# Optimization experiments

Hardware: AMD Instinct MI355X
Metric: run time of the kernel (lower is better)

Reference implementation:

```python
import math
import jax, jax.numpy as jnp
from jax import lax


D_MODEL = 1024
BATCH = 4
SEQ = 4096
DEPTH = 1
DEC_BATCH = 128
DEC_SEQ = 1
PAST_LEN = 8192

HEAD_DIM = 64
MIX_WIDTH = D_MODEL
N_HEADS_A = MIX_WIDTH // 2 // HEAD_DIM
N_HEADS_B = MIX_WIDTH // 2 // HEAD_DIM
N_KV_B = N_HEADS_B // 4
GQA_GROUP = N_HEADS_B // N_KV_B
A_PATTERNS = ((128, 1), (512, 4), (2048, 16))
A_WINDOW_MAX = 2048
B_WINDOW = 128
BLK = 128
D_FF = 2816
NUM_BUCKETS = 32
MAX_DISTANCE = 2048
N_HEADS_TOTAL = N_HEADS_A + N_HEADS_B
ALPHA = (2 * DEPTH) ** 0.25
BETA = (8 * DEPTH) ** -0.25
LN_EPS = 1e-5
NEG = -1e30
SCALE = HEAD_DIM ** -0.5
PROJ_COLS = 3 * N_HEADS_A * HEAD_DIM + N_HEADS_B * HEAD_DIM + 2 * N_KV_B * HEAD_DIM


def t5_bucket(n):
    max_exact = NUM_BUCKETS // 2
    nf = jnp.maximum(n, 1).astype(jnp.float32)
    large = max_exact + (jnp.log(nf / max_exact) / math.log(MAX_DISTANCE / max_exact)
                         * (NUM_BUCKETS - max_exact)).astype(jnp.int32)
    return jnp.where(n < max_exact, n, jnp.minimum(large, NUM_BUCKETS - 1))


def layer_norm(x, g, b):
    xf = x.astype(jnp.float32)
    mu = jnp.mean(xf, -1, keepdims=True)
    var = jnp.mean(jnp.square(xf - mu), -1, keepdims=True)
    return ((xf - mu) * lax.rsqrt(var + LN_EPS) * g + b).astype(x.dtype)


def swiglu(h, wg, wu, wd):
    return (jax.nn.silu(h @ wg) * (h @ wu)) @ wd


def softmax_parts(s, sink):
    m = jnp.max(s, -1, keepdims=True)
    if sink is not None:
        m = jnp.maximum(m, sink)
    p = jnp.exp(s - m)
    den = jnp.sum(p, -1, keepdims=True)
    if sink is not None:
        den = den + jnp.exp(sink - m)
    return p, den, m


def banded_attn(q, k, v, bias_heads, step, win_units, sink):
    N, L, Hk, G, hd = q.shape
    nb = L // BLK
    qb = q.reshape(N, nb, BLK, Hk, G, hd)
    kb = k.reshape(N, nb, BLK, Hk, hd)
    vb = v.reshape(N, nb, BLK, Hk, hd)
    pad = ((0, 0), (1, 0), (0, 0), (0, 0), (0, 0))
    kk = jnp.concatenate([jnp.pad(kb, pad)[:, :-1], kb], axis=2)
    vv = jnp.concatenate([jnp.pad(vb, pad)[:, :-1], vb], axis=2)
    dist = jnp.arange(BLK)[:, None] + BLK - jnp.arange(2 * BLK)[None, :]
    valid = (dist >= 0) & (dist <= win_units)
    bias = bias_heads[t5_bucket(jnp.maximum(dist, 0) * step)].astype(jnp.float32)
    bias = jnp.where(valid[..., None], bias, NEG)
    bias = bias.transpose(2, 0, 1).reshape(Hk, G, BLK, 2 * BLK)
    first = (jnp.arange(nb)[:, None] == 0) & (jnp.arange(2 * BLK)[None, :] < BLK)
    s = jnp.einsum('nbqhgd,nbkhd->nbhgqk', qb, kk).astype(jnp.float32) * SCALE + bias
    s = jnp.where(first[None, :, None, None, None, :], NEG, s)
    sink_b = None if sink is None else sink.astype(jnp.float32).reshape(1, 1, Hk, G, 1, 1)
    p, den, m = softmax_parts(s, sink_b)
    o = jnp.einsum('nbhgqk,nbkhd->nbqhgd', p, vv.astype(jnp.float32))
    o = o / den[..., 0].transpose(0, 1, 4, 2, 3)[..., None]
    lse = (m + jnp.log(den))[..., 0].transpose(0, 1, 4, 2, 3)
    return o.reshape(N, L, Hk, G, hd), lse.reshape(N, L, Hk, G)


def gathered_attn(q, kfull, vfull, base, bias_heads, step, win_units, sink):
    N, T, Hk, G, hd = q.shape
    i = jnp.arange(win_units + 1)
    idx = base + jnp.arange(T)[:, None] - step * i[None, :]
    valid = idx >= 0
    idxc = jnp.maximum(idx, 0)
    kg = kfull[:, idxc]
    vg = vfull[:, idxc]
    bias = bias_heads[t5_bucket(i * step)].astype(jnp.float32).T.reshape(Hk, G, win_units + 1)
    s = jnp.einsum('nthgd,ntkhd->nthgk', q, kg).astype(jnp.float32) * SCALE + bias
    s = jnp.where(valid[None, :, None, None, :], s, NEG)
    sink_b = None if sink is None else sink.astype(jnp.float32).reshape(1, 1, Hk, G, 1)
    p, den, m = softmax_parts(s, sink_b)
    o = jnp.einsum('nthgk,ntkhd->nthgd', p, vg.astype(jnp.float32)) / den
    return o, (m + jnp.log(den))[..., 0]


def split_proj(h, w_in):
    na = N_HEADS_A * HEAD_DIM
    nq = N_HEADS_B * HEAD_DIM
    nkv = N_KV_B * HEAD_DIM
    pre = h.shape[:-1]
    proj = h @ w_in
    qa, ka, va, qb, kb, vb = jnp.split(proj, [na, 2 * na, 3 * na, 3 * na + nq, 3 * na + nq + nkv], axis=-1)
    return (qa.reshape(*pre, N_HEADS_A, HEAD_DIM), ka.reshape(*pre, N_HEADS_A, HEAD_DIM),
            va.reshape(*pre, N_HEADS_A, HEAD_DIM), qb.reshape(*pre, N_KV_B, GQA_GROUP, HEAD_DIM),
            kb.reshape(*pre, N_KV_B, HEAD_DIM), vb.reshape(*pre, N_KV_B, HEAD_DIM))


def merge_branches(outs, lses):
    w = jax.nn.softmax(jnp.stack(lses), axis=0)
    return jnp.einsum('rbsh,rbshd->bshd', w, jnp.stack(outs))


def mixer_prompt(h, w_in, w_out, sinks, rel_bias):
    Bn, S, _ = h.shape
    qa, ka, va, qb, kb, vb = split_proj(h, w_in)
    outs, lses = [], []
    for window, dil in A_PATTERNS:
        L = S // dil
        Lp = -(-L // BLK) * BLK

        def to_res(t):
            t = t.reshape(Bn, L, dil, N_HEADS_A, HEAD_DIM).transpose(0, 2, 1, 3, 4)
            t = t.reshape(Bn * dil, L, N_HEADS_A, HEAD_DIM)
            return jnp.pad(t, ((0, 0), (0, Lp - L), (0, 0), (0, 0)))

        o, lse = banded_attn(to_res(qa)[:, :, :, None, :], to_res(ka), to_res(va),
                             rel_bias[:, :N_HEADS_A], dil, window // dil, None)
        o = o[:, :L, :, 0].reshape(Bn, dil, L, N_HEADS_A, HEAD_DIM).transpose(0, 2, 1, 3, 4)
        lse = lse[:, :L, :, 0].reshape(Bn, dil, L, N_HEADS_A).transpose(0, 2, 1, 3)
        outs.append(o.reshape(Bn, S, N_HEADS_A, HEAD_DIM))
        lses.append(lse.reshape(Bn, S, N_HEADS_A))
    oa = merge_branches(outs, lses)
    ob, _ = banded_attn(qb, kb, vb, rel_bias[:, N_HEADS_A:], 1, B_WINDOW, sinks)
    mixed = jnp.concatenate([oa.reshape(Bn, S, -1), ob.reshape(Bn, S, -1)], -1).astype(h.dtype)
    ra = min(A_WINDOW_MAX, S)
    rb = min(B_WINDOW, S)
    return mixed @ w_out, ka[:, S - ra:], va[:, S - ra:], kb[:, S - rb:], vb[:, S - rb:]


def mixer_sample(h, ca_k, ca_v, cb_k, cb_v, w_in, w_out, sinks, rel_bias):
    Bn, T, _ = h.shape
    qa, ka, va, qb, kb, vb = split_proj(h, w_in)
    kfa = jnp.concatenate([ca_k, ka.astype(ca_k.dtype)], 1)
    vfa = jnp.concatenate([ca_v, va.astype(ca_v.dtype)], 1)
    outs, lses = [], []
    for window, dil in A_PATTERNS:
        o, lse = gathered_attn(qa[:, :, :, None, :], kfa, vfa, ca_k.shape[1],
                               rel_bias[:, :N_HEADS_A], dil, window // dil, None)
        outs.append(o[:, :, :, 0])
        lses.append(lse[:, :, :, 0])
    oa = merge_branches(outs, lses)
    kfb = jnp.concatenate([cb_k, kb.astype(cb_k.dtype)], 1)
    vfb = jnp.concatenate([cb_v, vb.astype(cb_v.dtype)], 1)
    ob, _ = gathered_attn(qb, kfb, vfb, cb_k.shape[1], rel_bias[:, N_HEADS_A:], 1, B_WINDOW, sinks)
    mixed = jnp.concatenate([oa.reshape(Bn, T, -1), ob.reshape(Bn, T, -1)], -1).astype(h.dtype)
    return mixed @ w_out, ka, va, kb, vb


def trunk(x, c, mixer, w_ada, b_ada, ffn1_wg, ffn1_wu, ffn1_wd, ffn2_wg, ffn2_wu, ffn2_wd, ln_g, ln_b):
    ak, av, bk, bv = [], [], [], []
    for l in range(DEPTH):
        mod = (jax.nn.silu(c) @ w_ada[l] + b_ada[l]).reshape(c.shape[0], 9, 1, D_MODEL)
        h = x * (1 + mod[:, 1]) + mod[:, 0]
        x = layer_norm(ALPHA * x + 0.5 * mod[:, 2] * swiglu(h, ffn1_wg[l], ffn1_wu[l], ffn1_wd[l]),
                       ln_g[l, 0], ln_b[l, 0])
        h = x * (1 + mod[:, 4]) + mod[:, 3]
        out, k_a, v_a, k_b, v_b = mixer(l, h)
        x = layer_norm(ALPHA * x + mod[:, 5] * out, ln_g[l, 1], ln_b[l, 1])
        h = x * (1 + mod[:, 7]) + mod[:, 6]
        x = layer_norm(ALPHA * x + 0.5 * mod[:, 8] * swiglu(h, ffn2_wg[l], ffn2_wu[l], ffn2_wd[l]),
                       ln_g[l, 2], ln_b[l, 2])
        ak.append(k_a); av.append(v_a); bk.append(k_b); bv.append(v_b)
    return x, jnp.stack(ak), jnp.stack(av), jnp.stack(bk), jnp.stack(bv)


def setup_inputs(seed: int = 0) -> dict:
    key = jax.random.key(seed)
    ks = jax.random.split(key, 24)

    def nrm(k, shape, s):
        return jax.random.normal(k, shape, jnp.float32) * s

    a_rows = min(A_WINDOW_MAX, PAST_LEN)
    b_rows = min(B_WINDOW, PAST_LEN)
    na = N_HEADS_A * HEAD_DIM
    nq = N_HEADS_B * HEAD_DIM
    nkv = N_KV_B * HEAD_DIM
    col_scale = jnp.concatenate([jnp.ones((2 * na,), jnp.float32), jnp.full((na,), BETA, jnp.float32),
                                 jnp.ones((nq + nkv,), jnp.float32), jnp.full((nkv,), BETA, jnp.float32)])
    return {
        "x_prompt": nrm(ks[0], (BATCH, SEQ, D_MODEL), 1.0),
        "x_sample": nrm(ks[1], (DEC_BATCH, DEC_SEQ, D_MODEL), 1.0),
        "cache_a_k": nrm(ks[2], (DEPTH, DEC_BATCH, a_rows, N_HEADS_A, HEAD_DIM), 1.0),
        "cache_a_v": nrm(ks[3], (DEPTH, DEC_BATCH, a_rows, N_HEADS_A, HEAD_DIM), BETA),
        "cache_b_k": nrm(ks[4], (DEPTH, DEC_BATCH, b_rows, N_KV_B, HEAD_DIM), 1.0),
        "cache_b_v": nrm(ks[5], (DEPTH, DEC_BATCH, b_rows, N_KV_B, HEAD_DIM), BETA),
        "c_prompt": nrm(ks[6], (BATCH, D_MODEL), 1.0),
        "c_sample": nrm(ks[7], (DEC_BATCH, D_MODEL), 1.0),
        "rel_bias": nrm(ks[8], (NUM_BUCKETS, N_HEADS_TOTAL), 0.5),
        "w_ada": nrm(ks[9], (DEPTH, D_MODEL, 9 * D_MODEL), 0.5 * D_MODEL ** -0.5),
        "b_ada": nrm(ks[10], (DEPTH, 9 * D_MODEL), 0.02),
        "ffn1_wg": nrm(ks[11], (DEPTH, D_MODEL, D_FF), D_MODEL ** -0.5),
        "ffn1_wu": nrm(ks[12], (DEPTH, D_MODEL, D_FF), D_MODEL ** -0.5),
        "ffn1_wd": nrm(ks[13], (DEPTH, D_FF, D_MODEL), BETA * D_FF ** -0.5),
        "w_in": nrm(ks[14], (DEPTH, D_MODEL, PROJ_COLS), D_MODEL ** -0.5) * col_scale,
        "w_out": nrm(ks[15], (DEPTH, MIX_WIDTH, D_MODEL), BETA * MIX_WIDTH ** -0.5),
        "sinks": nrm(ks[16], (DEPTH, N_HEADS_B), 0.5),
        "ffn2_wg": nrm(ks[17], (DEPTH, D_MODEL, D_FF), D_MODEL ** -0.5),
        "ffn2_wu": nrm(ks[18], (DEPTH, D_MODEL, D_FF), D_MODEL ** -0.5),
        "ffn2_wd": nrm(ks[19], (DEPTH, D_FF, D_MODEL), BETA * D_FF ** -0.5),
        "ln_g": 1.0 + nrm(ks[20], (DEPTH, 3, D_MODEL), 0.05),
        "ln_b": nrm(ks[21], (DEPTH, 3, D_MODEL), 0.05),
    }


def reference(x_prompt, x_sample, cache_a_k, cache_a_v, cache_b_k, cache_b_v, c_prompt, c_sample,
              rel_bias, w_ada, b_ada, ffn1_wg, ffn1_wu, ffn1_wd, w_in, w_out, sinks,
              ffn2_wg, ffn2_wu, ffn2_wd, ln_g, ln_b):
    def mix_p(l, h):
        return mixer_prompt(h, w_in[l], w_out[l], sinks[l], rel_bias)

    def mix_s(l, h):
        return mixer_sample(h, cache_a_k[l], cache_a_v[l], cache_b_k[l], cache_b_v[l],
# ... rest of the reference not shown
```

## Files before the change

kernel.hip:

```cpp
#include <hip/hip_runtime.h>
#include <cstdio>
#include <cstdint>
#include <cstddef>
namespace pg8 {
#define PG8_LAS __attribute__((address_space(3)))
typedef unsigned short bf16_t;
typedef short bf16x8 __attribute__((ext_vector_type(8)));
typedef float f32x4 __attribute__((ext_vector_type(4)));
typedef unsigned u32x4 __attribute__((ext_vector_type(4)));
constexpr int BM = 256, BK = 64, HALF = 128, HTB = HALF * BK * 2  , STAGE_BYTES = 8 * HTB, NXCD = 8, WGM = 8;

__host__ __device__ __forceinline__ int lds_byte(int r, int c) { const int st = (r >> 4) * 2 + (c >> 5), rr = r & 15, cc = c & 31, ob = rr * 64 + cc * 2; return st * 1024 + (ob ^ (((ob >> 9) & 1) << 5)); }
__host__ __device__ __forceinline__ void stage_rc(int b, int& R, int& C) { const int st = b / 1024, sb = b % 1024, swz = sb ^ (((sb >> 9) & 1) << 5); R = (st >> 1) * 16 + swz / 64; C = (st & 1) * 32 + (swz % 64) / 2; }
__host__ __device__ __forceinline__ int perm32(int rho) { const int n = rho >> 4, i = rho & 15; return 8 * (i >> 2) + 4 * n + (i & 3); }

struct Unit { int pm, pn, k0, nt; };
struct Gemm { const bf16_t* A; const bf16_t* Bt; int M, N, K; int sa, sb; int wid; };
__device__ __forceinline__ int fresh_lane() { int z = 0; asm volatile("" : "+v"(z)); return (int)__builtin_amdgcn_mbcnt_hi(~0u, __builtin_amdgcn_mbcnt_lo(~0u, (unsigned)z)); }
typedef int v4i_t __attribute__((ext_vector_type(4)));
typedef int v8i_t __attribute__((ext_vector_type(8)));
template <bool FP8> struct FragT;
template <> struct FragT<false> {
    struct A { bf16x8 k[2]; };
    static __device__ __forceinline__ void load(A& d, const PG8_LAS unsigned char* p) { d.k[0] = *(const PG8_LAS bf16x8*)p; d.k[1] = *(const PG8_LAS bf16x8*)(p + 1024); }
// ... 250 lines not shown
#undef PG8_SA
#undef PG8_SB
#undef PG8_STAGE
#undef PG8_RS_voffA
#undef PG8_RS_voffB
#undef PG8_LDA
#undef PG8_LDB
#undef PG8_MMA
#undef PG8_WAIT_V
#undef PG8_WAIT_L
#undef PG8_BAR
#undef PG8_SCHED
}
}
constexpr int D = 1024, DFF = 2816, NPROJ = 2304, SEQ = 4096, NBATCH = 4, MP = NBATCH * SEQ, NS = 128, M_REAL = MP + NS, M_PAD = 16640;
constexpr int NMOD = 9 * D;
constexpr float LN_EPS = 1e-5f;
constexpr float ALPHA = 1.189207115002721f;
constexpr float LOG2E = 1.4426950408889634f;
constexpr float QSCALE = 0.125f * LOG2E;
constexpr float NEGV = -1e30f;
constexpr int NWAVES = 8;
#ifndef FP8_UP
#define FP8_UP true
#endif
#ifndef FP8_DOWN
#define FP8_DOWN true
#endif

constexpr size_t MiB = 1u << 20;
constexpr size_t WS_CTL = 0, CTL_ZERO_BYTES = 1 * MiB;
constexpr size_t WS_WGU1 = 2 * MiB, WS_WD1 = 13 * MiB, WS_WIN = 19 * MiB, WS_WOUT = 24 * MiB, WS_WGU2 = 26 * MiB, WS_WD2 = 37 * MiB, WS_WADA = 43 * MiB;
constexpr size_t WS_AMOD = 61 * MiB, WS_MOD = 62 * MiB, WS_SQ = 71 * MiB + 512 * 1024, WS_H = 72 * MiB, WS_ACT = 105 * MiB, WS_Z = 195 * MiB, WS_X1 = 260 * MiB, WS_X2 = 325 * MiB;
constexpr size_t WS_QKV = 390 * MiB, WS_OA = 464 * MiB, WS_LSE = 512 * MiB, WS_MIX = 514 * MiB, WS_SLAB = 548 * MiB, WS_END = 554 * MiB;
static_assert(WS_MOD + (size_t)256 * NMOD * 4 <= WS_SQ && WS_SQ + (size_t)NS * 1024 * 4 <= WS_H && WS_H + (size_t)M_PAD * D * 2 <= WS_ACT && WS_ACT + (size_t)M_PAD * DFF * 2 <= WS_Z, "ws map 1");
static_assert(WS_Z + (size_t)M_PAD * D * 4 <= WS_X1 && WS_QKV + (size_t)M_PAD * NPROJ * 2 <= WS_OA && WS_OA + (size_t)3 * MP * 512 * 2 <= WS_LSE && WS_LSE + (size_t)3 * MP * 8 * 4 <= WS_MIX && WS_MIX + (size_t)M_PAD * D * 2 <= WS_SLAB && WS_SLAB + (size_t)11 * 128 * 1024 * 4 <= WS_END, "ws map 2");
constexpr int CW_BAR = 4096;

constexpr int RING_OFF = 0, RING_BYTES = 131072;
constexpr int LDSCTL_OFF = RING_BYTES, MISC_OFF = LDSCTL_OFF + 320;
constexpr int LDS_BYTES = 147456;

#define GAS __attribute__((address_space(1)))
#define LAS __attribute__((address_space(3)))
typedef unsigned short bf16;
typedef unsigned v4u __attribute__((ext_vector_type(4)));
typedef unsigned v2u __attribute__((ext_vector_type(2)));
typedef float f32x4 __attribute__((ext_vector_type(4)));
typedef short bf16x8 __attribute__((ext_vector_type(8)));
typedef float f32x16 __attribute__((ext_vector_type(16)));
typedef GAS unsigned gu32;
#define RLX_AGENT __ATOMIC_RELAXED, __HIP_MEMORY_SCOPE_AGENT
#define LDS_WAIT() asm volatile("s_waitcnt lgkmcnt(0)" ::: "memory")
__device__ __forceinline__ unsigned f2bf(float f) { unsigned u = __builtin_bit_cast(unsigned, f); return (u + 0x7fffu + ((u >> 16) & 1u)) >> 16; }
__device__ __forceinline__ unsigned pk2(float lo, float hi) { return f2bf(lo) | (f2bf(hi) << 16); }
__device__ __forceinline__ float bf2f(unsigned short b) { return __builtin_bit_cast(float, (unsigned)b << 16); }
#define XB_TMO      128
#define XB_XCNT(j)  (256  + 64 * (j))
#define XB_XSUB(j)  (1280 + 64 * (j))
#define XB_XGEN(j)  (2304 + 64 * (j))
#define XB_TOP      3328
#define XB_TOPGEN   3392
#define XCD_BAR_WORDS 3456
#define XB_SPIN_CAP (1u << 18)

__device__ __forceinline__ unsigned xb_ld(unsigned* p)              { return __hip_atomic_load(p, __ATOMIC_RELAXED, __HIP_MEMORY_SCOPE_AGENT); }
__device__ __forceinline__ unsigned xb_add(unsigned* p, unsigned v) { return __hip_atomic_fetch_add(p, v, __ATOMIC_RELAXED, __HIP_MEMORY_SCOPE_AGENT); }
__device__ __forceinline__ unsigned xb_xcc_id() { return (unsigned)__builtin_amdgcn_s_getreg((3 << 11) | 20) & 0xFu; }
#define XB_SPIN(cond, bar) do { unsigned _sp = 0; while (cond) { __builtin_amdgcn_s_sleep(1); \
    if ((++_sp & 255u) == 0u) { if (xb_ld(&(bar)[XB_TMO])) break; if (_sp > XB_SPIN_CAP) { atomicAdd(&(bar)[XB_TMO], 1u); break; } } } } while (0)

struct XcdBarrier {
    unsigned* bar; unsigned x;
    volatile LAS unsigned* st;
// ... 135 lines not shown
        for (int d0 = 0; d0 < 4; ++d0) vf[kt][d0] = *(const bf16x8*)(vrow + 16 * d0);
    }
    float m = s[0][0];
#pragma unroll
    for (int kt = 0; kt < 5; ++kt)
#pragma unroll
        for (int r = 0; r < 16; ++r) m = fmaxf(m, s[kt][r]);
    m = fmaxf(m, __shfl_xor(m, 32));
    if (has_sink) m = fmaxf(m, sink2);
    float den = 0.f;
#pragma unroll
    for (int kt = 0; kt < 5; ++kt)
#pragma unroll
        for (int r = 0; r < 16; ++r) { const float p = __builtin_amdgcn_exp2f(s[kt][r] - m); s[kt][r] = p; den += p; }
    den += __shfl_xor(den, 32);
    if (has_sink) den += __builtin_amdgcn_exp2f(sink2 - m);
    bf16x8 I0, I1;
#pragma unroll
    for (int j = 0; j < 8; ++j) { const bool on = (((q >> 3) & 1) == hi) && ((q & 7) == j);
        I0[j] = (on && (q >> 4) == 0) ? (short)0x3F80 : (short)0; I1[j] = (on && (q >> 4) == 1) ? (short)0x3F80 : (short)0; }
    o[0] = (f32x16){}; o[1] = (f32x16){};
#pragma unroll
    for (int kt = 0; kt < 5; ++kt) {
        f32x16 X0 = (f32x16){}, X1 = (f32x16){};
        X0 = __builtin_amdgcn_mfma_f32_32x32x16_bf16(vf[kt][0], I0, X0, 0, 0, 0); X0 = __builtin_amdgcn_mfma_f32_32x32x16_bf16(vf[kt][1], I1, X0, 0, 0, 0);
        X1 = __builtin_amdgcn_mfma_f32_32x32x16_bf16(vf[kt][2], I0, X1, 0, 0, 0); X1 = __builtin_amdgcn_mfma_f32_32x32x16_bf16(vf[kt][3], I1, X1, 0, 0, 0);
        { const bf16x8 pa = PACK8(s[kt], 0); o[0] = __builtin_amdgcn_mfma_f32_32x32x16_bf16(PACK8(X0, 0), pa, o[0], 0, 0, 0); o[1] = __builtin_amdgcn_mfma_f32_32x32x16_bf16(PACK8(X1, 0), pa, o[1], 0, 0, 0); }
        { const bf16x8 pa = PACK8(s[kt], 1); o[0] = __builtin_amdgcn_mfma_f32_32x32x16_bf16(PACK8(X0, 1), pa, o[0], 0, 0, 0); o[1] = __builtin_amdgcn_mfma_f32_32x32x16_bf16(PACK8(X1, 1), pa, o[1], 0, 0, 0); }
    }
    const float inv = 1.0f / den;
#pragma unroll
    for (int r = 0; r < 16; ++r) { o[0][r] *= inv; o[1][r] *= inv; }
    lse2 = m + __builtin_log2f(den);
}
__device__ __forceinline__ void sample_task(bool isB, int n, int h, const float* sq, const float* rel_bias, const float* sinks,
                                            const float* cache_k, const float* cache_v, const float* own_k, const float* own_v, bf16* mix, LAS float* pbuf) {
    const int lane = pg8::fresh_lane();
    f32x4 qv[16];
    { const f32x4* qp = (const f32x4*)(sq + (size_t)n * 1024 + (isB ? 512 : 0) + h * 64);
#pragma unroll
      for (int i = 0; i < 16; ++i) qv[i] = qp[i]; }
    const int nvis = isB ? 129 : 321, npass = isB ? 3 : 6;
    const int rowstride = isB ? 128 : 512, nrows = isB ? 128 : 2048, hcol = isB ? (h >> 2) * 64 : h * 64;
    const float* ck = cache_k + (size_t)n * nrows * rowstride + hcol;
    const float* cv = cache_v + (size_t)n * nrows * rowstride + hcol;
    const float* ok = own_k + (size_t)n * rowstride + hcol;
    const float* ov = own_v + (size_t)n * rowstride + hcol;
    const int bcol = isB ? 8 + h : h;
    float lmax = NEGV;
#pragma unroll 2
    for (int pass = 0; pass < npass; ++pass) {
        const int v = pass * 64 + lane; const bool valid = v < nvis;
        int dl = isB ? v : (v < 129 ? v : (v < 225 ? 128 + 4 * (v - 128) : 512 + 16 * (v - 224)));
        if (!valid) dl = 0;
        const f32x4* kp = (const f32x4*)(dl == 0 ? ok : ck + (size_t)(nrows - dl) * rowstride);
        float dot = 0.f;
#pragma unroll
        for (int i = 0; i < 16; ++i) { const f32x4 kk = kp[i]; dot += (kk[0] * qv[i][0] + kk[1] * qv[i][1]) + (kk[2] * qv[i][2] + kk[3] * qv[i][3]); }
        float lm = 0.f;
        if (!isB) { const int mult = (dl <= 128 ? 1 : 0) + ((dl <= 512 && (dl & 3) == 0) ? 1 : 0) + ((dl & 15) == 0 ? 1 : 0); lm = mult == 3 ? 1.5849625007211562f : (mult == 2 ? 1.0f : 0.f); }
        float s = dot + rel_bias[t5_bucket(dl) * 16 + bcol] * LOG2E + lm;
        s = valid ? s : NEGV;
        pbuf[v] = s; lmax = fmaxf(lmax, s);
    }
    float m = wave_max(lmax);
    const float sink2 = isB ? sinks[h] * LOG2E : NEGV;
// ... 95 lines not shown
#define b_ada IN_(10)
#define sinks IN_(16)
#define ln_g IN_(20)
#define ln_b IN_(21)
#define OUTP (args.out)
#define o_pak (args.out + 16908288)
#define o_pav (args.out + 21102592)
#define o_pbk (args.out + 25296896)
#define o_pbv (args.out + 25362432)
#define o_sak (args.out + 25427968)
#define o_sav (args.out + 25493504)
#define o_sbk (args.out + 25559040)
#define o_sbv (args.out + 25575424)
#define WGU1 ((bf16*)(args.ws + WS_WGU1))
#define WD1 ((bf16*)(args.ws + WS_WD1))
#define WIN ((bf16*)(args.ws + WS_WIN))
#define WOUT ((bf16*)(args.ws + WS_WOUT))
#define WGU2 ((bf16*)(args.ws + WS_WGU2))
#define WD2 ((bf16*)(args.ws + WS_WD2))
#define WADA ((bf16*)(args.ws + WS_WADA))
#define AMOD ((bf16*)(args.ws + WS_AMOD))
#define MOD ((float*)(args.ws + WS_MOD))
#define SQ ((float*)(args.ws + WS_SQ))
#define H ((bf16*)(args.ws + WS_H))
#define ACT ((bf16*)(args.ws + WS_ACT))
#define Z ((float*)(args.ws + WS_Z))
#define X1 ((float*)(args.ws + WS_X1))
#define X2 ((float*)(args.ws + WS_X2))
#define QKV ((bf16*)(args.ws + WS_QKV))
#define OA ((bf16*)(args.ws + WS_OA))
#define LSE ((float*)(args.ws + WS_LSE))
#define MIX ((bf16*)(args.ws + WS_MIX))
#define SLAB ((float*)(args.ws + WS_SLAB))
    {
        LAS float* scr = (LAS float*)(F.lds + RING_OFF + F.wave * 16384);
        constexpr int NITEMS = 2 * (3 * 16 * 88) + 16 * 72 + 16 * 32 + 16 * 288;
        for (int it = gw; it < NITEMS; it += NGW) {
            int r = it;
            if (p0_matrix<true, FP8_UP>(r, args.in[11], D, DFF, WGU1, 0, 64.f, scr, F.lane)) continue;
            if (p0_matrix<true, FP8_UP>(r, args.in[12], D, DFF, WGU1, 1, 64.f, scr, F.lane)) continue;
            if (p0_matrix<false, FP8_DOWN>(r, args.in[13], DFF, D, WD1, 0, 128.f, scr, F.lane)) continue;
            if (p0_matrix<false, false>(r, args.in[14], D, NPROJ, WIN, 0, 1.f, scr, F.lane)) continue;
            if (p0_matrix<false, false>(r, args.in[15], D, D, WOUT, 0, 1.f, scr, F.lane)) continue;
            if (p0_matrix<true, FP8_UP>(r, args.in[17], D, DFF, WGU2, 0, 64.f, scr, F.lane)) continue;
            if (p0_matrix<true, FP8_UP>(r, args.in[18], D, DFF, WGU2, 1, 64.f, scr, F.lane)) continue;
            if (p0_matrix<false, FP8_DOWN>(r, args.in[19], DFF, D, WD2, 0, 128.f, scr, F.lane)) continue;
            p0_matrix<false, false>(r, w_ada, D, NMOD, WADA, 0, 1.f, scr, F.lane);
        }
        for (int r = gw; r < 256; r += NGW) {
            v2u* orow = (v2u*)(AMOD + (size_t)r * D) + F.lane;
            const float* crow_ = r < 4 ? c_prompt + (size_t)r * D : (r < 132 ? c_sample + (size_t)(r - 4) * D : nullptr);
#pragma unroll
            for (int j = 0; j < 4; ++j) { v2u w; w.x = 0u; w.y = 0u;
                if (crow_) { const f32x4 c = ((const f32x4*)crow_)[F.lane + 64 * j]; f32x4 sv;
#pragma unroll
                    for (int e = 0; e < 4; ++e) sv[e] = c[e] * __builtin_amdgcn_rcpf(1.0f + __builtin_amdgcn_exp2f(-LOG2E * c[e]));
                    w.x = pk2(sv[0], sv[1]); w.y = pk2(sv[2], sv[3]); }
                orow[64 * j] = w; }
        }
        for (int r = gw; r < 256; r += NGW) {
            bf16* base = (r < 128 ? H : MIX) + (size_t)(M_REAL + (r & 127)) * D;
            v4u zz = (v4u){0u, 0u, 0u, 0u}; ((v4u*)base)[F.lane] = zz; ((v4u*)base)[F.lane + 64] = zz;
        }
    }
    xcd_barrier(bar);
    REFRESH();
// ... 13 lines not shown
        for (int j = 0; j < 4; ++j) { const f32x4 hh = xr[64 * j] * (mr[256 + 64 * j] + 1.0f) + mr[64 * j];
            if (FP8_UP) hrow8[64 * j] = pg8::pk4_fp8(hh[0], hh[1], hh[2], hh[3]);
            else { v2u w; w.x = pk2(hh[0], hh[1]); w.y = pk2(hh[2], hh[3]); hrow[64 * j] = w; } }
    }
    xcd_barrier(bar);
    REFRESH();
    {
        constexpr int KU = FP8_UP ? D / 2 : D;
        pg8::Gemm g{H, WGU1, M_PAD, 2 * DFF, KU, 0x7c7c7c7c, 0x7c7c7c7c, F.wave}; pg8::StaticOrder S; S.init(M_PAD, 2 * DFF, KU, F.G, (int)blockIdx.x);
        pg8::EpiSwiGLU<FP8_DOWN> E{ACT, DFF};
        pg8::gemm_phase<pg8::EpiSwiGLU<FP8_DOWN>, pg8::StaticOrder, true, true, FP8_UP>(F.lds + RING_OFF, g, S, E);
    }
    xcd_barrier(bar);
    REFRESH();
    {
        constexpr int KD = FP8_DOWN ? DFF / 2 : DFF;
        pg8::Gemm g{ACT, WD1, M_PAD, D, KD, 0x7a7a7a7a, 0x7a7a7a7a, F.wave}; pg8::TailSplitOrder S; S.init(KD, FP8_DOWN ? 2 : 4, F.G, (int)blockIdx.x);
        pg8::EpiF32Z E{Z, SLAB};
        pg8::gemm_phase<pg8::EpiF32Z, pg8::TailSplitOrder, true, true, FP8_DOWN>(F.lds + RING_OFF, g, S, E);
    }
    xcd_barrier(bar);
    REFRESH();
    ln_rows<1, 11>(F, x_prompt, x_sample, Z, SLAB, MOD, 2, 0.5f, ln_g, ln_b, X1, H, 3, 4);
    xcd_barrier(bar);
    REFRESH();
    {
        pg8::Gemm g{H, WIN, M_PAD, NPROJ, D, 0, 0, F.wave}; pg8::StaticOrder S; S.init(M_PAD, NPROJ, D, F.G, (int)blockIdx.x);
        pg8::EpiQKV E{QKV, SQ, o_pak, o_pav, o_pbk, o_pbv, o_sak, o_sav, o_sbk, o_sbv, QSCALE};
        pg8::gemm_phase<pg8::EpiQKV, pg8::StaticOrder, true, true>(F.lds + RING_OFF, g, S, E);
    }
    xcd_barrier(bar);
    REFRESH();
    {
        LAS float* tabs = (LAS float*)(F.lds + RING_OFF);
        for (int idx = F.tid; idx < 4 * 8 * 192; idx += NWAVES * 64) {
            const int type = idx / 1536, h = (idx / 192) & 7, i = idx % 192, dist = 159 - i;
            float v = NEGV;
            if (dist >= 0 && dist <= 128) { const int dil = type == 1 ? 4 : (type == 2 ? 16 : 1); v = rel_bias[t5_bucket(dist * dil) * 16 + (type == 3 ? 8 + h : h)] * LOG2E; }
            tabs[idx] = v;
        }
        __syncthreads();
        LAS float* pbuf = (LAS float*)(F.lds + RING_OFF + 32768 + F.wave * 2048);
#ifndef ATT_PARTS
#define ATT_PARTS 2
#endif
#ifndef ATT_EXTRA_SAMPLE
#define ATT_EXTRA_SAMPLE false
#endif
        for (int part = 0; part < ATT_PARTS; ++part) {
            const bool do_sample = part < 2 ? ((part == 0) == (F.wave < 4)) : ATT_EXTRA_SAMPLE;
            if (do_sample) {
                for (int st = gw; st < 2 * NS * 8; st += NGW) {
                    const bool isB = (st & 1) != 0; const int r = st >> 1, n = r >> 3, h = r & 7;
                    sample_task(isB, n, h, SQ, rel_bias, sinks, isB ? cache_b_k : cache_a_k, isB ? cache_b_v : cache_a_v, isB ? o_sbk : o_sak, isB ? o_sbv : o_sav, MIX, pbuf);
                }
            } else {
                for (int task = gw; task < 4 * 4096; task += NGW) {
                    const int type = task >> 12, rem = task & 4095, w8 = rem & 7, grp = rem >> 3, h = grp & 7, x2 = grp >> 3, b = x2 >> 4, y2 = x2 & 15;
                    const int dil = type == 1 ? 4 : (type == 2 ? 16 : 1);
                    const int gpc = 16 / dil, rc = y2 / gpc, qblk = (y2 % gpc) * 8 + w8, j0 = 32 * qblk;
                    const size_t stride = (size_t)dil * NPROJ;
                    const bf16* base = QKV + (size_t)(b * SEQ + rc) * NPROJ;
                    const bf16 *Qb, *Kb, *Vb;
                    if (type < 3) { Qb = base + h * 64; Kb = base + 512 + h * 64; Vb = base + 1024 + h * 64; }
                    else { Qb = base + 1536 + h * 64; Kb = base + 2048 + (h >> 2) * 64; Vb = base + 2176 + (h >> 2) * 64; }
                    f32x16 o[2]; float lse2;
                    band_task(Qb, Kb, Vb, stride, j0, tabs + (type * 8 + h) * 192, type == 3, type == 3 ? sinks[h] * LOG2E : 0.f, o, lse2);
                    const int q = F.lane & 31, hi = F.lane >> 5;
                    const int token = b * SEQ + rc + dil * (j0 + q);
                    bf16* dst = type < 3 ? OA + ((size_t)type * MP + token) * 512 + h * 64 : MIX + (size_t)token * D + 512 + h * 64;
#pragma unroll
                    for (int nb = 0; nb < 2; ++nb)
#pragma unroll
                        for (int g4 = 0; g4 < 4; ++g4) { v2u w; w.x = cvtpk(o[nb][4 * g4 + 0], o[nb][4 * g4 + 1]); w.y = cvtpk(o[nb][4 * g4 + 2], o[nb][4 * g4 + 3]);
                            *(v2u*)(dst + 32 * nb + 8 * g4 + 4 * hi) = w; }
                    if (type < 3 && hi == 0) LSE[((size_t)type * MP + token) * 8 + h] = lse2;
                }
            }
        }
    }
    xcd_barrier(bar);
    REFRESH();
    for (int token = gw; token < MP; token += NGW) {
        const int h = F.lane >> 3;
        float l0 = LSE[((size_t)0 * MP + token) * 8 + h], l1 = LSE[((size_t)1 * MP + token) * 8 + h], l2 = LSE[((size_t)2 * MP + token) * 8 + h];
        const float mx = fmaxf(l0, fmaxf(l1, l2));
        float w0 = __builtin_amdgcn_exp2f(l0 - mx), w1 = __builtin_amdgcn_exp2f(l1 - mx), w2 = __builtin_amdgcn_exp2f(l2 - mx);
        const float inv = 1.0f / (w0 + w1 + w2); w0 *= inv; w1 *= inv; w2 *= inv;
        const v4u a0 = ((const v4u*)(OA + ((size_t)0 * MP + token) * 512))[F.lane], a1 = ((const v4u*)(OA + ((size_t)1 * MP + token) * 512))[F.lane], a2 = ((const v4u*)(OA + ((size_t)2 * MP + token) * 512))[F.lane];
        v4u w;
#pragma unroll
        for (int e = 0; e < 4; ++e) {
            const float lo = w0 * bf2f((unsigned short)(a0[e] & 0xffffu)) + w1 * bf2f((unsigned short)(a1[e] & 0xffffu)) + w2 * bf2f((unsigned short)(a2[e] & 0xffffu));
            const float hi_ = w0 * bf2f((unsigned short)(a0[e] >> 16)) + w1 * bf2f((unsigned short)(a1[e] >> 16)) + w2 * bf2f((unsigned short)(a2[e] >> 16));
            w[e] = pk2(lo, hi_);
        }
        ((v4u*)(MIX + (size_t)token * D))[F.lane] = w;
    }
    xcd_barrier(bar);
    REFRESH();
    {
        pg8::Gemm g{MIX, WOUT, M_PAD, D, D, 0, 0, F.wave}; pg8::TailSplitOrder S; S.init(D, 4, F.G, (int)blockIdx.x);
        pg8::EpiF32Z E{Z, SLAB};
        pg8::gemm_phase<pg8::EpiF32Z, pg8::TailSplitOrder, true, true>(F.lds + RING_OFF, g, S, E);
    }
    xcd_barrier(bar);
    REFRESH();
    ln_rows<(FP8_UP ? 2 : 1), 4>(F, X1, X1 + (size_t)MP * D, Z, SLAB, MOD, 5, 1.0f, ln_g + D, ln_b + D, X2, H, 6, 7);
    xcd_barrier(bar);
    REFRESH();
    {
        constexpr int KU = FP8_UP ? D / 2 : D;
        pg8::Gemm g{H, WGU2, M_PAD, 2 * DFF, KU, 0x7c7c7c7c, 0x7c7c7c7c, F.wave}; pg8::StaticOrder S; S.init(M_PAD, 2 * DFF, KU, F.G, (int)blockIdx.x);
        pg8::EpiSwiGLU<FP8_DOWN> E{ACT, DFF};
        pg8::gemm_phase<pg8::EpiSwiGLU<FP8_DOWN>, pg8::StaticOrder, true, true, FP8_UP>(F.lds + RING_OFF, g, S, E);
// ... 28 lines not shown
#undef b_ada
#undef sinks
#undef ln_g
#undef ln_b
#undef OUTP
#undef o_pak
#undef o_pav
#undef o_pbk
#undef o_pbv
#undef o_sak
#undef o_sav
#undef o_sbk
#undef o_sbv
#undef WGU1
#undef WD1
#undef WIN
#undef WOUT
#undef WGU2
#undef WD2
#undef WADA
#undef AMOD
#undef MOD
#undef SQ
#undef H
#undef ACT
#undef Z
#undef X1
#undef X2
#undef QKV
#undef OA
#undef LSE
#undef MIX
#undef SLAB
extern "C" void kernel_launch(void* const* d_in, const int* in_sizes, int n_in, void* d_out, int out_size, void* d_ws, size_t ws_size, hipStream_t stream) {
    static int grid = 0;
    if (grid == 0) {
        if (n_in != 22 || out_size != 25591808 || ws_size < WS_END) { fprintf(stderr, "kernel_launch: unexpected shapes (n_in %d out %d ws %zu)\n", n_in, out_size, ws_size); grid = -1; return; }
        int dev = 0, cus = 0, per_cu = 0;
        if (hipGetDevice(&dev) != hipSuccess || hipDeviceGetAttribute(&cus, hipDeviceAttributeMultiprocessorCount, dev) != hipSuccess) { grid = -1; return; }
        if (hipFuncSetAttribute((const void*)mega_fwd, hipFuncAttributeMaxDynamicSharedMemorySize, LDS_BYTES) != hipSuccess) { fprintf(stderr, "kernel_launch: hipFuncSetAttribute failed\n"); grid = -1; return; }
        if (hipOccupancyMaxActiveBlocksPerMultiprocessor(&per_cu, (const void*)mega_fwd, NWAVES * 64, LDS_BYTES) != hipSuccess || per_cu < 1)
            fprintf(stderr, "kernel_launch: occupancy query reports %d workgroups per CU\n", per_cu);
        (void)hipGetLastError();
        grid = cus;
    }
    if (grid < 0) return;
    if (hipMemsetAsync((char*)d_ws + WS_CTL, 0, CTL_ZERO_BYTES, stream) != hipSuccess) return;
    Args a{};
    for (int i = 0; i < 22; ++i) a.in[i] = (const float*)d_in[i];
    a.out = (float*)d_out; a.ws = (unsigned char*)d_ws;
    hipLaunchKernelGGL(mega_fwd, dim3(grid), dim3(NWAVES * 64), LDS_BYTES, stream, a);
}
```

Baseline: 927.3 us.

## Restructure attention phase with workgroup-wide pipelined band units and split sample-A decode

Replaces per-wave band attention tasks with workgroup-level units that DMA K/V rows into LDS via global_load_lds, double-buffering K and prefetching the next unit's Q while computing the current one. The per-type relative-bias table is now built per unit from a compact LDS copy of rel_bias and sinks. Sample-side branch A decode is rewritten so all 8 waves of a workgroup split the 321 visible keys across two halves, with a cross-wave LDS combine and a later global merge of the two partials; branch B sample tasks run on even waves only. This is meant to reduce redundant global K/V loads and improve load balance, at the cost of more LDS, extra barriers and an additional workspace partial buffer.

```diff
diff --git a/kernel.hip b/kernel.hip
--- a/kernel.hip
+++ b/kernel.hip
@@ -306,14 +306,15 @@
 constexpr size_t WS_CTL = 0, CTL_ZERO_BYTES = 1 * MiB;
 constexpr size_t WS_WGU1 = 2 * MiB, WS_WD1 = 13 * MiB, WS_WIN = 19 * MiB, WS_WOUT = 24 * MiB, WS_WGU2 = 26 * MiB, WS_WD2 = 37 * MiB, WS_WADA = 43 * MiB;
 constexpr size_t WS_AMOD = 61 * MiB, WS_MOD = 62 * MiB, WS_SQ = 71 * MiB + 512 * 1024, WS_H = 72 * MiB, WS_ACT = 105 * MiB, WS_Z = 195 * MiB, WS_X1 = 260 * MiB, WS_X2 = 325 * MiB;
-constexpr size_t WS_QKV = 390 * MiB, WS_OA = 464 * MiB, WS_LSE = 512 * MiB, WS_MIX = 514 * MiB, WS_SLAB = 548 * MiB, WS_END = 554 * MiB;
+constexpr size_t WS_QKV = 390 * MiB, WS_OA = 464 * MiB, WS_LSE = 512 * MiB, WS_MIX = 514 * MiB, WS_SLAB = 548 * MiB, WS_PART = 554 * MiB, WS_END = 555 * MiB;
 static_assert(WS_MOD + (size_t)256 * NMOD * 4 <= WS_SQ && WS_SQ + (size_t)NS * 1024 * 4 <= WS_H && WS_H + (size_t)M_PAD * D * 2 <= WS_ACT && WS_ACT + (size_t)M_PAD * DFF * 2 <= WS_Z, "ws map 1");
 static_assert(WS_Z + (size_t)M_PAD * D * 4 <= WS_X1 && WS_QKV + (size_t)M_PAD * NPROJ * 2 <= WS_OA && WS_OA + (size_t)3 * MP * 512 * 2 <= WS_LSE && WS_LSE + (size_t)3 * MP * 8 * 4 <= WS_MIX && WS_MIX + (size_t)M_PAD * D * 2 <= WS_SLAB && WS_SLAB + (size_t)11 * 128 * 1024 * 4 <= WS_END, "ws map 2");
 constexpr int CW_BAR = 4096;
 
 constexpr int RING_OFF = 0, RING_BYTES = 131072;
-constexpr int LDSCTL_OFF = RING_BYTES, MISC_OFF = LDSCTL_OFF + 320;
-constexpr int LDS_BYTES = 147456;
+constexpr int ATT_TAB_OFF = 147456, ATT_RELS_OFF = 148480;
+constexpr int LDSCTL_OFF = 151552, MISC_OFF = LDSCTL_OFF + 320;
+constexpr int LDS_BYTES = 155648;
 
 #define GAS __attribute__((address_space(1)))
 #define LAS __attribute__((address_space(3)))
@@ -515,6 +516,173 @@
 #pragma unroll
     for (int r = 0; r < 16; ++r) { o[0][r] *= inv; o[1][r] *= inv; }
     lse2 = m + __builtin_log2f(den);
+}
+__device__ __forceinline__ float dppf(float x, int ctrl_quad_b1) { return x; }
+#define DPP_ADD(x, CTRL) ((x) + __builtin_bit_cast(float, __builtin_amdgcn_update_dpp(0, __builtin_bit_cast(int, (x)), (CTRL), 0xF, 0xF, true)))
+__device__ __forceinline__ float row16_sum(float x) {
+    x = DPP_ADD(x, 0xB1);
+    x = DPP_ADD(x, 0x4E);
+    x = DPP_ADD(x, 0x141);
+    x = DPP_ADD(x, 0x140);
+    return x;
+}
+__device__ __forceinline__ int sa_dist(int v) { return v < 129 ? v : (v < 225 ? 128 + 4 * (v - 128) : 512 + 16 * (v - 224)); }
+__device__ __forceinline__ void sampleA_wave(int n, int hf, int w, const float* sq, const LAS float* tabS, const float* cache_k, const float* cache_v, const float* own_k, const float* own_v, LAS float* PS) {
+    const int lane = pg8::fresh_lane(), hd0 = lane >> 4, dq = 4 * (lane & 15);
+    const f32x4 q0 = *(const f32x4*)(sq + (size_t)n * 1024 + hd0 * 64 + dq), q1 = *(const f32x4*)(sq + (size_t)n * 1024 + (4 + hd0) * 64 + dq);
+    const float* ckn = cache_k + (size_t)n * 2048 * 512 + 4 * lane; const float* cvn = cache_v + (size_t)n * 2048 * 512 + 4 * lane;
+    const float* okn = own_k + (size_t)n * 512 + 4 * lane; const float* ovn = own_v + (size_t)n * 512 + 4 * lane;
+    float m0 = NEGV, m1 = NEGV, den0 = 0.f, den1 = 0.f; f32x4 o0 = (f32x4){0.f, 0.f, 0.f, 0.f}, o1 = o0;
+#pragma unroll 1
+    for (int c = 0; c < 3; ++c) {
+        f32x4 kA[7], kB[7], vA[7], vB[7]; float s0[7], s1[7];
+#pragma unroll
+        for (int j = 0; j < 7; ++j) { const int v = hf + 2 * (w + 8 * (7 * c + j));
+            if (v < 321) { const int dl = sa_dist(v); const float* kp = dl == 0 ? okn : ckn + (size_t)(2048 - dl) * 512; const float* vp = dl == 0 ? ovn : cvn + (size_t)(2048 - dl) * 512;
+                kA[j] = *(const f32x4*)kp; kB[j] = *(const f32x4*)(kp + 256); vA[j] = *(const f32x4*)vp; vB[j] = *(const f32x4*)(vp + 256); } }
+        float mx0 = m0, mx1 = m1;
+#pragma unroll
+        for (int j = 0; j < 7; ++j) { const int v = hf + 2 * (w + 8 * (7 * c + j)); s0[j] = NEGV; s1[j] = NEGV;
+            if (v < 321) { const int dl = sa_dist(v);
+                const float d0 = row16_sum((kA[j][0] * q0[0] + kA[j][1] * q0[1]) + (kA[j][2] * q0[2] + kA[j][3] * q0[3]));
+                const float d1 = row16_sum((kB[j][0] * q1[0] + kB[j][1] * q1[1]) + (kB[j][2] * q1[2] + kB[j][3] * q1[3]));
+                const int mult = (dl <= 128 ? 1 : 0) + ((dl <= 512 && (dl & 3) == 0) ? 1 : 0) + ((dl & 15) == 0 ? 1 : 0);
+                const float lm = mult == 3 ? 1.5849625007211562f : (mult == 2 ? 1.0f : 0.f);
+                const int bk = t5_bucket(dl) * 16;
+                s0[j] = d0 + tabS[bk + hd0] + lm; s1[j] = d1 + tabS[bk + 4 + hd0] + lm; mx0 = fmaxf(mx0, s0[j]); mx1 = fmaxf(mx1, s1[j]); } }
+        const float c0 = __builtin_amdgcn_exp2f(m0 - mx0), c1 = __builtin_amdgcn_exp2f(m1 - mx1);
+        den0 *= c0; den1 *= c1; o0 = o0 * c0; o1 = o1 * c1; m0 = mx0; m1 = mx1;
+#pragma unroll
+        for (int j = 0; j < 7; ++j) { const int v = hf + 2 * (w + 8 * (7 * c + j));
+            if (v < 321) { const float p0 = __builtin_amdgcn_exp2f(s0[j] - mx0), p1 = __builtin_amdgcn_exp2f(s1[j] - mx1); den0 += p0; den1 += p1; o0 += vA[j] * p0; o1 += vB[j] * p1; } }
+    }
+    LAS float* ps = PS + (w * 64 + lane) * 12;
+    ps[0] = m0; ps[1] = den0; ps[2] = o0[0]; ps[3] = o0[1]; ps[4] = o0[2]; ps[5] = o0[3]; ps[6] = m1; ps[7] = den1; ps[8] = o1[0]; ps[9] = o1[1]; ps[10] = o1[2]; ps[11] = o1[3];
+}
+__device__ __forceinline__ void sampleA_combine(int n, int hf, int tid, const LAS float* PS, float* PARTO, float* PARTM, float* PARTD) {
+    if (tid < 128) { const int X = tid >> 6, l = tid & 63;
+        float M = NEGV;
+#pragma unroll
+        for (int w = 0; w < 8; ++w) M = fmaxf(M, PS[(w * 64 + l) * 12 + 6 * X]);
+        float den = 0.f; f32x4 o = (f32x4){0.f, 0.f, 0.f, 0.f};
+#pragma unroll
+        for (int w = 0; w < 8; ++w) { const LAS float* p = PS + (w * 64 + l) * 12 + 6 * X; const float e = __builtin_amdgcn_exp2f(p[0] - M); den += p[1] * e; o += (f32x4){p[2], p[3], p[4], p[5]} * e; }
+        *(f32x4*)(PARTO + (size_t)(2 * n + hf) * 512 + 256 * X + 4 * l) = o;
+        if ((l & 15) == 0) { PARTM[(2 * n + hf) * 8 + 4 * X + (l >> 4)] = M; PARTD[(2 * n + hf) * 8 + 4 * X + (l >> 4)] = den; } }
+}
+
+struct AUnit { const bf16 *Q, *K, *V; size_t stride; int J0, type, h, token0, dil; };
+__device__ __forceinline__ AUnit attn_decode_unit(int U, const bf16* QKVp) {
+    AUnit u; const int type = U >> 9, rem = U & 511, h = rem & 7, x2 = rem >> 3, b = x2 >> 4, y2 = x2 & 15;
+    const int dil = type == 1 ? 4 : (type == 2 ? 16 : 1), gpc = 16 / dil, rc = y2 / gpc, g8 = y2 % gpc;
+    const bf16* base = QKVp + (size_t)(b * SEQ + rc) * NPROJ;
+    if (type < 3) { u.Q = base + h * 64; u.K = base + 512 + h * 64; u.V = base + 1024 + h * 64; }
+    else { u.Q = base + 1536 + h * 64; u.K = base + 2048 + (h >> 2) * 64; u.V = base + 2176 + (h >> 2) * 64; }
+    u.stride = (size_t)dil * NPROJ; u.J0 = 256 * g8; u.type = type; u.h = h; u.token0 = b * SEQ + rc; u.dil = dil; return u;
+}
+__device__ __forceinline__ void attn_dma_rows(const bf16* G, size_t stride, int Jfirst, LAS unsigned char* buf, int w, int lane) {
+    const int r8 = lane >> 3, slot = lane & 7;
+#pragma unroll
+    for (int i = 0; i < 6; ++i) { const int p = w + 8 * i; int jj = Jfirst + 8 * p + r8; jj = jj < 0 ? 0 : jj;
+        const int c = slot ^ ((4 * p + (r8 >> 1)) & 7);
+        __builtin_amdgcn_global_load_lds((const unsigned*)(G + (size_t)jj * stride + 8 * c), (LAS unsigned*)(buf + p * 1024), 16, 0, 0); }
+}
+#define AT_WAITV(n) asm volatile("s_waitcnt vmcnt(" #n ")" ::: "memory")
+#define AT_BAR() do { asm volatile("s_waitcnt lgkmcnt(0)" ::: "memory"); __builtin_amdgcn_s_barrier(); asm volatile("" ::: "memory"); } while (0)
+__device__ __forceinline__ void attn_load_q(bf16x8 (&qf)[4], const bf16* qrow) {
+    asm volatile("global_load_dwordx4 %0, %1, off" : "=&v"(qf[0]) : "v"(qrow) : "memory");
+    asm volatile("global_load_dwordx4 %0, %1, off offset:32" : "=&v"(qf[1]) : "v"(qrow) : "memory");
+    asm volatile("global_load_dwordx4 %0, %1, off offset:64" : "=&v"(qf[2]) : "v"(qrow) : "memory");
+    asm volatile("global_load_dwordx4 %0, %1, off offset:96" : "=&v"(qf[3]) : "v"(qrow) : "memory");
+}
+#define AT_WAITV_Q(n) asm volatile("s_waitcnt vmcnt(" #n ")" : "+v"(qf[0]), "+v"(qf[1]), "+v"(qf[2]), "+v"(qf[3]) :: "memory")
+__device__ __forceinline__ void attn_units(LAS unsigned char* lds, int w, int vcu, int G, const bf16* QKVp, bf16* OAp, float* LSEp, bf16* MIXp) {
+    const int lane = pg8::fresh_lane(), q = lane & 31, hi = lane >> 5;
+    const int pr = (q & ~12) | ((q & 4) << 1) | ((q & 8) >> 1), f = (pr >> 1) & 7, tb = 8 * hi - q + 31;
+    LAS unsigned char* VB = lds + 98304; LAS float* tab = (LAS float*)(lds + ATT_TAB_OFF); const LAS float* relS = (const LAS float*)(lds + ATT_RELS_OFF);
+    const int nU = (2048 - vcu + G - 1) / G;
+    bf16x8 I0, I1;
+#pragma unroll
+    for (int j = 0; j < 8; ++j) { const bool on = (((q >> 3) & 1) == hi) && ((q & 7) == j);
+        I0[j] = (on && (q >> 4) == 0) ? (short)0x3F80 : (short)0; I1[j] = (on && (q >> 4) == 1) ? (short)0x3F80 : (short)0; }
+    AUnit u = attn_decode_unit(vcu, QKVp);
+    bf16x8 qf[4];
+    attn_load_q(qf, u.Q + (size_t)(u.J0 + 32 * w + q) * u.stride + 8 * hi);
+    attn_dma_rows(u.K, u.stride, u.J0 - 128, lds, w, lane);
+    attn_dma_rows(u.V, u.stride, u.J0 - 128, VB, w, lane);
+    if (nU > 1) { const AUnit u1 = attn_decode_unit(vcu + G, QKVp); attn_dma_rows(u1.K, u1.stride, u1.J0 - 128, lds + 49152, w, lane); }
+#pragma unroll 1
+    for (int i = 0; i < nU; ++i) {
+        LAS unsigned char* Kb = lds + (i & 1) * 49152;
+        { const int t = w * 64 + lane; if (t < 192) { const int dist = 159 - t; float v = NEGV;
+            if (dist >= 0 && dist <= 128) v = relS[t5_bucket(dist * u.dil) * 16 + (u.type == 3 ? 8 + u.h : u.h)];
+            tab[t] = v; } }
+        if (i + 1 < nU) AT_WAITV_Q(12); else AT_WAITV_Q(6);
+        AT_BAR();
+        const int j0 = u.J0 + 32 * w;
+        f32x16 s[5];
+#pragma unroll
+        for (int kt = 0; kt < 5; ++kt) {
+            const LAS unsigned char* krow = Kb + (32 * (w + kt) + pr) * 128;
+            f32x16 c;
+#pragma unroll
+            for (int r = 0; r < 16; ++r) c[r] = tab[tb + 32 * kt + 16 * (r >> 3) + (r & 7)];
+#pragma unroll
+            for (int d0 = 0; d0 < 4; ++d0) { const bf16x8 kf = *(const LAS bf16x8*)(krow + (((2 * d0 + hi) ^ f) << 4)); c = __builtin_amdgcn_mfma_f32_32x32x16_bf16(kf, qf[d0], c, 0, 0, 0); }
+            if (j0 < 128) {
+#pragma unroll
+                for (int r = 0; r < 16; ++r) { const int jr = j0 - 128 + 32 * kt + 16 * (r >> 3) + 8 * hi + (r & 7); if (jr < 0) c[r] = NEGV; }
+            }
+            s[kt] = c;
+        }
+        AUnit un = u;
+        if (i + 1 < nU) { un = attn_decode_unit(vcu + (i + 1) * G, QKVp); attn_load_q(qf, un.Q + (size_t)(un.J0 + 32 * w + q) * un.stride + 8 * hi); }
+        const bool has_sink = u.type == 3; const float sink2 = relS[512 + u.h];
+        float m = s[0][0];
+#pragma unroll
+        for (int kt = 0; kt < 5; ++kt)
+#pragma unroll
+            for (int r = 0; r < 16; ++r) m = fmaxf(m, s[kt][r]);
+        m = fmaxf(m, __shfl_xor(m, 32));
+        if (has_sink) m = fmaxf(m, sink2);
+        float den = 0.f;
+#pragma unroll
+        for (int kt = 0; kt < 5; ++kt)
+#pragma unroll
+            for (int r = 0; r < 16; ++r) { const float p = __builtin_amdgcn_exp2f(s[kt][r] - m); s[kt][r] = p; den += p; }
+        den += __shfl_xor(den, 32);
+        if (has_sink) den += __builtin_amdgcn_exp2f(sink2 - m);
+        if (i + 1 < nU) AT_WAITV(10); else AT_WAITV(0);
+        AT_BAR();
+        f32x16 o[2]; o[0] = (f32x16){}; o[1] = (f32x16){};
+#pragma unroll
+        for (int kt = 0; kt < 5; ++kt) {
+            const LAS unsigned char* vrow = VB + (32 * (w + kt) + pr) * 128;
+            bf16x8 vf[4];
+#pragma unroll
+            for (int d0 = 0; d0 < 4; ++d0) vf[d0] = *(const LAS bf16x8*)(vrow + (((2 * d0 + hi) ^ f) << 4));
+            f32x16 X0 = (f32x16){}, X1 = (f32x16){};
+            X0 = __builtin_amdgcn_mfma_f32_32x32x16_bf16(vf[0], I0, X0, 0, 0, 0); X0 = __builtin_amdgcn_mfma_f32_32x32x16_bf16(vf[1], I1, X0, 0, 0, 0);
+            X1 = __builtin_amdgcn_mfma_f32_32x32x16_bf16(vf[2], I0, X1, 0, 0, 0); X1 = __builtin_amdgcn_mfma_f32_32x32x16_bf16(vf[3], I1, X1, 0, 0, 0);
+            { const bf16x8 pa = PACK8(s[kt], 0); o[0] = __builtin_amdgcn_mfma_f32_32x32x16_bf16(PACK8(X0, 0), pa, o[0], 0, 0, 0); o[1] = __builtin_amdgcn_mfma_f32_32x32x16_bf16(PACK8(X1, 0), pa, o[1], 0, 0, 0); }
+            { const bf16x8 pa = PACK8(s[kt], 1); o[0] = __builtin_amdgcn_mfma_f32_32x32x16_bf16(PACK8(X0, 1), pa, o[0], 0, 0, 0); o[1] = __builtin_amdgcn_mfma_f32_32x32x16_bf16(PACK8(X1, 1), pa, o[1], 0, 0, 0); }
+        }
+        const float inv = 1.0f / den;
+        const int token = u.token0 + u.dil * (j0 + q);
+        bf16* dst = u.type < 3 ? OAp + ((size_t)u.type * MP + token) * 512 + u.h * 64 : MIXp + (size_t)token * D + 512 + u.h * 64;
+#pragma unroll
+        for (int nb = 0; nb < 2; ++nb)
+#pragma unroll
+            for (int g4 = 0; g4 < 4; ++g4) { v2u wv; wv.x = cvtpk(o[nb][4 * g4 + 0] * inv, o[nb][4 * g4 + 1] * inv); wv.y = cvtpk(o[nb][4 * g4 + 2] * inv, o[nb][4 * g4 + 3] * inv);
+                *(v2u*)(dst + 32 * nb + 8 * g4 + 4 * hi) = wv; }
+        if (u.type < 3 && hi == 0) LSEp[((size_t)u.type * MP + token) * 8 + u.h] = m + __builtin_log2f(den);
+        AT_BAR();
+        if (i + 1 < nU) {
+            u = un;
+            attn_dma_rows(u.V, u.stride, u.J0 - 128, VB, w, lane);
+            if (i + 2 < nU) { const AUnit u2 = attn_decode_unit(vcu + (i + 2) * G, QKVp); attn_dma_rows(u2.K, u2.stride, u2.J0 - 128, Kb, w, lane); }
+        }
+    }
 }
 __device__ __forceinline__ void sample_task(bool isB, int n, int h, const float* sq, const float* rel_bias, const float* sinks,
                                             const float* cache_k, const float* cache_v, const float* own_k, const float* own_v, bf16* mix, LAS float* pbuf) {
@@ -676,6 +844,9 @@
 #define LSE ((float*)(args.ws + WS_LSE))
 #define MIX ((bf16*)(args.ws + WS_MIX))
 #define SLAB ((float*)(args.ws + WS_SLAB))
+#define PARTO ((float*)(args.ws + WS_PART))
+#define PARTM ((float*)(args.ws + WS_PART + 524288))
+#define PARTD ((float*)(args.ws + WS_PART + 524288 + 8192))
     {
         LAS float* scr = (LAS float*)(F.lds + RING_OFF + F.wave * 16384);
         constexpr int NITEMS = 2 * (3 * 16 * 88) + 16 * 72 + 16 * 32 + 16 * 288;
@@ -755,55 +926,36 @@
     xcd_barrier(bar);
     REFRESH();
     {
-        LAS float* tabs = (LAS float*)(F.lds + RING_OFF);
-        for (int idx = F.tid; idx < 4 * 8 * 192; idx += NWAVES * 64) {
-            const int type = idx / 1536, h = (idx / 192) & 7, i = idx % 192, dist = 159 - i;
-            float v = NEGV;
-            if (dist >= 0 && dist <= 128) { const int dil = type == 1 ? 4 : (type == 2 ? 16 : 1); v = rel_bias[t5_bucket(dist * dil) * 16 + (type == 3 ? 8 + h : h)] * LOG2E; }
-            tabs[idx] = v;
-        }
+        LAS float* relS = (LAS float*)(F.lds + ATT_RELS_OFF);
+        for (int idx = F.tid; idx < 520; idx += NWAVES * 64) relS[idx] = (idx < 512 ? rel_bias[idx] : sinks[idx - 512]) * LOG2E;
         __syncthreads();
-        LAS float* pbuf = (LAS float*)(F.lds + RING_OFF + 32768 + F.wave * 2048);
-#ifndef ATT_PARTS
-#define ATT_PARTS 2
-#endif
-#ifndef ATT_EXTRA_SAMPLE
-#define ATT_EXTRA_SAMPLE false
-#endif
-        for (int part = 0; part < ATT_PARTS; ++part) {
-            const bool do_sample = part < 2 ? ((part == 0) == (F.wave < 4)) : ATT_EXTRA_SAMPLE;
-            if (do_sample) {
-                for (int st = gw; st < 2 * NS * 8; st += NGW) {
-                    const bool isB = (st & 1) != 0; const int r = st >> 1, n = r >> 3, h = r & 7;
-                    sample_task(isB, n, h, SQ, rel_bias, sinks, isB ? cache_b_k : cache_a_k, isB ? cache_b_v : cache_a_v, isB ? o_sbk : o_sak, isB ? o_sbv : o_sav, MIX, pbuf);
-                }
-            } else {
-                for (int task = gw; task < 4 * 4096; task += NGW) {
-                    const int type = task >> 12, rem = task & 4095, w8 = rem & 7, grp = rem >> 3, h = grp & 7, x2 = grp >> 3, b = x2 >> 4, y2 = x2 & 15;
-                    const int dil = type == 1 ? 4 : (type == 2 ? 16 : 1);
-                    const int gpc = 16 / dil, rc = y2 / gpc, qblk = (y2 % gpc) * 8 + w8, j0 = 32 * qblk;
-                    const size_t stride = (size_t)dil * NPROJ;
-                    const bf16* base = QKV + (size_t)(b * SEQ + rc) * NPROJ;
-                    const bf16 *Qb, *Kb, *Vb;
-                    if (type < 3) { Qb = base + h * 64; Kb = base + 512 + h * 64; Vb = base + 1024 + h * 64; }
-                    else { Qb = base + 1536 + h * 64; Kb = base + 2048 + (h >> 2) * 64; Vb = base + 2176 + (h >> 2) * 64; }
-                    f32x16 o[2]; float lse2;
-                    band_task(Qb, Kb, Vb, stride, j0, tabs + (type * 8 + h) * 192, type == 3, type == 3 ? sinks[h] * LOG2E : 0.f, o, lse2);
-                    const int q = F.lane & 31, hi = F.lane >> 5;
-                    const int token = b * SEQ + rc + dil * (j0 + q);
-                    bf16* dst = type < 3 ? OA + ((size_t)type * MP + token) * 512 + h * 64 : MIX + (size_t)token * D + 512 + h * 64;
-#pragma unroll
-                    for (int nb = 0; nb < 2; ++nb)
-#pragma unroll
-                        for (int g4 = 0; g4 < 4; ++g4) { v2u w; w.x = cvtpk(o[nb][4 * g4 + 0], o[nb][4 * g4 + 1]); w.y = cvtpk(o[nb][4 * g4 + 2], o[nb][4 * g4 + 3]);
-                            *(v2u*)(dst + 32 * nb + 8 * g4 + 4 * hi) = w; }
-                    if (type < 3 && hi == 0) LSE[((size_t)type * MP + token) * 8 + h] = lse2;
-                }
-            }
-        }
-    }
-    xcd_barrier(bar);
-    REFRESH();
+        LAS float* PS = (LAS float*)(F.lds + RING_OFF);
+        for (int ht = F.vcu; ht < 2 * NS; ht += F.G) {
+            sampleA_wave(ht >> 1, ht & 1, F.wave, SQ, relS, cache_a_k, cache_a_v, o_sak, o_sav, PS);
+            __syncthreads();
+            sampleA_combine(ht >> 1, ht & 1, F.tid, PS, PARTO, PARTM, PARTD);
+            __syncthreads();
+        }
+        if ((F.wave & 1) == 0) {
+            LAS float* pbuf = (LAS float*)(F.lds + RING_OFF + 32768 + F.wave * 2048);
+            for (int st = (gw >> 1); st < NS * 8; st += (NGW >> 1)) sample_task(true, st >> 3, st & 7, SQ, rel_bias, sinks, cache_b_k, cache_b_v, o_sbk, o_sbv, MIX, pbuf);
+        }
+        asm volatile("s_waitcnt vmcnt(0) lgkmcnt(0)" ::: "memory");
+        __syncthreads();
+        attn_units(F.lds + RING_OFF, F.wave, F.vcu, F.G, QKV, OA, LSE, MIX);
+    }
+    xcd_barrier(bar);
+    REFRESH();
+    for (int n = gw; n < NS; n += NGW) {
+        const int h = F.lane >> 3;
+        const float Ma = PARTM[(2 * n) * 8 + h], Mb = PARTM[(2 * n + 1) * 8 + h], Mx = fmaxf(Ma, Mb);
+        const float ea = __builtin_amdgcn_exp2f(Ma - Mx), eb = __builtin_amdgcn_exp2f(Mb - Mx);
+        const float inv = 1.0f / (PARTD[(2 * n) * 8 + h] * ea + PARTD[(2 * n + 1) * 8 + h] * eb);
+        const f32x4* pa = (const f32x4*)(PARTO + (size_t)(2 * n) * 512) + 2 * F.lane; const f32x4* pb = (const f32x4*)(PARTO + (size_t)(2 * n + 1) * 512) + 2 * F.lane;
+        const f32x4 r0 = (pa[0] * ea + pb[0] * eb) * inv, r1 = (pa[1] * ea + pb[1] * eb) * inv;
+        v4u wv; wv.x = pk2(r0[0], r0[1]); wv.y = pk2(r0[2], r0[3]); wv.z = pk2(r1[0], r1[1]); wv.w = pk2(r1[2], r1[3]);
+        ((v4u*)(MIX + (size_t)(MP + n) * D))[F.lane] = wv;
+    }
     for (int token = gw; token < MP; token += NGW) {
         const int h = F.lane >> 3;
         float l0 = LSE[((size_t)0 * MP + token) * 8 + h], l1 = LSE[((size_t)1 * MP + token) * 8 + h], l2 = LSE[((size_t)2 * MP + token) * 8 + h];
@@ -898,6 +1050,9 @@
 #undef LSE
 #undef MIX
 #undef SLAB
+#undef PARTO
+#undef PARTM
+#undef PARTD
 extern "C" void kernel_launch(void* const* d_in, const int* in_sizes, int n_in, void* d_out, int out_size, void* d_ws, size_t ws_size, hipStream_t stream) {
     static int grid = 0;
     if (grid == 0) {
```

Result: faster. 857.8 us (-7.5%).
